# Kernel tuning notes

Measured on AMD Instinct MI355X. Metric: run time of the kernel, lower is better.

## Reference

```python
import jax
import jax.numpy as jnp
from jax import lax


D_MODEL = 1024
BATCH = 8
SEQ = 8192
DEPTH = 1

GRID_W = 64
CTX_LEN = 256
D_MIX = D_MODEL
GLA_WIDTH = D_MIX // 2
GLA_HEADS = 4
GLA_DV = GLA_WIDTH // GLA_HEADS
GLA_DK = GLA_DV // 2
GLA_QK = GLA_HEADS * GLA_DK
GLA_LOWRANK = 16
GLA_TAU = 16.0
GLA_CHUNK = 64
SC_WIDTH = D_MIX - GLA_WIDTH
D_FF = 2816
EPS = 1e-6

COL_K = 0
COL_V = COL_K + GLA_QK
COL_AF = COL_V + GLA_WIDTH
COL_AB = COL_AF + GLA_LOWRANK
COL_Q = COL_AB + GLA_LOWRANK
COL_OG = COL_Q + GLA_QK
COL_SB = COL_OG + GLA_WIDTH
COL_SC = COL_SB + SC_WIDTH
COL_SX = COL_SC + SC_WIDTH
D_IN = COL_SX + SC_WIDTH


def rmsnorm(x, g):
    xf = x.astype(jnp.float32)
    y = xf * lax.rsqrt(jnp.mean(xf * xf, axis=-1, keepdims=True) + EPS)
    return (y * g.astype(jnp.float32)).astype(x.dtype)


def adaln(cond, w, b):
    return jax.nn.silu(cond) @ w + b


def modulate(h, shift, scale):
    return h * (1.0 + scale) + shift


def flip(a):
    return a[:, ::-1]


def gate_logdecay(a_low, w, b):
    a = (a_low @ w + b).astype(jnp.float32)
    return (jax.nn.log_sigmoid(a) / GLA_TAU).reshape(a.shape[0], a.shape[1], GLA_HEADS, GLA_DK)


def gla_inputs(p, w_af, b_af, w_ab, b_ab):
    bsz, t, _ = p.shape
    k = p[..., COL_K:COL_V].reshape(bsz, t, GLA_HEADS, GLA_DK)
    v = p[..., COL_V:COL_AF].reshape(bsz, t, GLA_HEADS, GLA_DV)
    g_f = gate_logdecay(p[..., COL_AF:COL_AB], w_af, b_af)
    g_b = gate_logdecay(p[..., COL_AB:COL_Q], w_ab, b_ab)
    return k, v, g_f, g_b


def gla_final_state(k, v, g):
    b = jnp.cumsum(g.astype(jnp.float32), axis=1)
    w = jnp.exp(b[:, -1:] - b)
    return jnp.einsum('bthk,bthv->bhkv', k.astype(jnp.float32) * w, v.astype(jnp.float32))


def gla_chunked(q, k, v, g, s0, strict):
    bsz, t, h, dk = q.shape
    dv = v.shape[-1]
    n = t // GLA_CHUNK

    def chunks(a):
        a = a.astype(jnp.float32).reshape(bsz, n, GLA_CHUNK, h, a.shape[-1])
        return jnp.moveaxis(a, 1, 0)

    pos = jnp.arange(GLA_CHUNK)
    mask = (pos[None, :] < pos[:, None]) if strict else (pos[None, :] <= pos[:, None])
    mask = mask[None, :, :, None, None]

    def step(s, inp):
        qc, kc, vc, gc = inp
        b = jnp.cumsum(gc, axis=1)
        o_inter = jnp.einsum('bihk,bhkv->bihv', qc * jnp.exp(b), s)
        decay = jnp.exp(jnp.where(mask, b[:, :, None] - b[:, None, :], -jnp.inf))
        att = jnp.einsum('bihk,bjhk,bijhk->bijh', qc, kc, decay)
        o_intra = jnp.einsum('bijh,bjhv->bihv', att, vc)
        b_last = b[:, -1]
        s_new = s * jnp.exp(b_last)[..., None] + jnp.einsum('bjhk,bjhv->bhkv', kc * jnp.exp(b_last[:, None] - b), vc)
        return s_new, o_inter + o_intra

    _, o = lax.scan(step, s0.astype(jnp.float32), (chunks(q), chunks(k), chunks(v), chunks(g)))
    return jnp.moveaxis(o, 0, 1).reshape(bsz, t, h, dv).astype(v.dtype)


def dwconv_row(u, w, b, rows, width):
    bsz, t, ch = u.shape
    up = jnp.pad(u.reshape(bsz, rows, width, ch), ((0, 0), (0, 0), (1, 1), (0, 0)))
    y = w[0] * up[:, :, :-2] + w[1] * up[:, :, 1:-1] + w[2] * up[:, :, 2:] + b
    return y.reshape(bsz, t, ch)


def dwconv_grid(u, w, b, rows, width):
    bsz, t, ch = u.shape
    up = jnp.pad(u.reshape(bsz, rows, width, ch), ((0, 0), (1, 1), (1, 1), (0, 0)))
    y = b
    for dr in range(3):
        for dc in range(3):
            y = y + w[dr, dc] * up[:, dr:dr + rows, dc:dc + width]
    return y.reshape(bsz, t, ch)


def token_mixers(p, s_f, s_b, rows, width, w_af, b_af, w_ab, b_ab, g_head, w_sc, b_sc):
    bsz, t, _ = p.shape
    k, v, g_f, g_b = gla_inputs(p, w_af, b_af, w_ab, b_ab)
    q = p[..., COL_Q:COL_OG].reshape(bsz, t, GLA_HEADS, GLA_DK) * (GLA_DK ** -0.5)
    og = p[..., COL_OG:COL_SB]
    o_f = gla_chunked(q, k, v, g_f, s_f, False)
    o_b = flip(gla_chunked(flip(q), flip(k), flip(v), flip(g_b), s_b, True))
    o_gla = rmsnorm(o_f + o_b, g_head).reshape(bsz, t, GLA_WIDTH) * jax.nn.silu(og)
    sb = p[..., COL_SB:COL_SC]
    sc = p[..., COL_SC:COL_SX]
    sx = p[..., COL_SX:D_IN]
    o_sc = sb * dwconv_row(sc * sx, w_sc, b_sc, rows, width)
    return jnp.concatenate([o_gla, o_sc], axis=-1)


def conv_ffn(h, rows, width, w_up, w_cf, b_cf, w_down):
    u, gate = jnp.split(h @ w_up, 2, axis=-1)
    u = dwconv_grid(u, w_cf, b_cf, rows, width)
    return (jax.nn.silu(u) * gate) @ w_down


def setup_inputs(seed: int = 0) -> dict:
    key = jax.random.key(seed)
    ks = jax.random.split(key, 24)

    def nrm(k, shape, s):
        return jax.random.normal(k, shape, jnp.float32) * s

    L = DEPTH
    return {
        'x': nrm(ks[0], (BATCH, SEQ, D_MODEL), 1.0),
        'c': nrm(ks[1], (BATCH, D_MODEL), 1.0),
        'ctx': nrm(ks[2], (BATCH, CTX_LEN, D_MODEL), 1.0),
        'c_ctx': nrm(ks[3], (D_MODEL,), 1.0),
        'w_ada': nrm(ks[4], (L, D_MODEL, 6 * D_MODEL), D_MODEL ** -0.5),
        'b_ada': nrm(ks[5], (L, 6 * D_MODEL), 0.01),
        'g_pre_mix': 1.0 + nrm(ks[6], (L, D_MODEL), 0.05),
        'g_post_mix': 1.0 + nrm(ks[7], (L, D_MODEL), 0.05),
        'g_pre_ffn': 1.0 + nrm(ks[8], (L, D_MODEL), 0.05),
        'g_post_ffn': 1.0 + nrm(ks[9], (L, D_MODEL), 0.05),
        'w_in': nrm(ks[10], (L, D_MODEL, D_IN), D_MODEL ** -0.5),
        'w_af': nrm(ks[11], (L, GLA_LOWRANK, GLA_QK), GLA_LOWRANK ** -0.5),
        'b_af': nrm(ks[12], (L, GLA_QK), 0.1),
        'w_ab': nrm(ks[13], (L, GLA_LOWRANK, GLA_QK), GLA_LOWRANK ** -0.5),
        'b_ab': nrm(ks[14], (L, GLA_QK), 0.1),
        'g_head': 1.0 + nrm(ks[15], (L, GLA_DV), 0.05),
        'w_sc': nrm(ks[16], (L, 3, SC_WIDTH), 0.5),
        'b_sc': nrm(ks[17], (L, SC_WIDTH), 0.01),
        'w_out': nrm(ks[18], (L, D_MIX, D_MODEL), D_MIX ** -0.5),
        'w_up': nrm(ks[19], (L, D_MODEL, 2 * D_FF), D_MODEL ** -0.5),
        'w_cf': nrm(ks[20], (L, 3, 3, D_FF), 1.0 / 3.0),
        'b_cf': nrm(ks[21], (L, D_FF), 0.01),
        'w_down': nrm(ks[22], (L, D_FF, D_MODEL), D_FF ** -0.5),
    }


def reference(x, c, ctx, c_ctx, w_ada, b_ada, g_pre_mix, g_post_mix, g_pre_ffn, g_post_ffn,
              w_in, w_af, b_af, w_ab, b_ab, g_head, w_sc, b_sc, w_out, w_up, w_cf, b_cf, w_down):
    rows = x.shape[1] // GRID_W
    ctx_len = ctx.shape[1]
    for i in range(DEPTH):
        update_ctx = i + 1 < DEPTH
        sh1, sc1, gt1, sh2, sc2, gt2 = jnp.split(adaln(c, w_ada[i], b_ada[i])[:, None, :], 6, axis=-1)
        csh1, csc1, cgt1, csh2, csc2, cgt2 = jnp.split(adaln(c_ctx, w_ada[i], b_ada[i]), 6, axis=-1)
        gla_p = (w_af[i], b_af[i], w_ab[i], b_ab[i])

        hc = modulate(rmsnorm(ctx, g_pre_mix[i]), csh1, csc1)
        pc = hc @ (w_in[i] if update_ctx else w_in[i][:, :COL_Q])
        kc, vc, gfc, gbc = gla_inputs(pc, *gla_p)
        s_f = gla_final_state(kc, vc, gfc)
        s_b = gla_final_state(flip(kc), flip(vc), flip(gbc))

        hx = modulate(rmsnorm(x, g_pre_mix[i]), sh1, sc1)
        yx = token_mixers(hx @ w_in[i], s_f, s_b, rows, GRID_W, *gla_p, g_head[i], w_sc[i], b_sc[i])
        x = x + gt1 * rmsnorm(yx @ w_out[i], g_post_mix[i])

        hx = modulate(rmsnorm(x, g_pre_ffn[i]), sh2, sc2)
        x = x + gt2 * rmsnorm(conv_ffn(hx, rows, GRID_W, w_up[i], w_cf[i], b_cf[i], w_down[i]), g_post_ffn[i])

        if update_ctx:
            zero_state = jnp.zeros_like(s_f)
            yc = token_mixers(pc, zero_state, zero_state, 1, ctx_len, *gla_p, g_head[i], w_sc[i], b_sc[i])
            ctx = ctx + cgt1 * rmsnorm(yc @ w_out[i], g_post_mix[i])
            hc = modulate(rmsnorm(ctx, g_pre_ffn[i]), csh2, csc2)
            ctx = ctx + cgt2 * rmsnorm(conv_ffn(hc, 1, ctx_len, w_up[i], w_cf[i], b_cf[i], w_down[i]), g_post_ffn[i])
    return x
```

## Files before the change

### kernel.hip

```cpp
#include <hip/hip_runtime.h>
#include <hip/hip_cooperative_groups.h>
#include <cstdio>
#include <cstdint>
namespace pg8 {
#define PG8_LAS __attribute__((address_space(3)))
typedef unsigned short bf16_t;
typedef short bf16x8 __attribute__((ext_vector_type(8)));
typedef float f32x4 __attribute__((ext_vector_type(4)));
typedef unsigned u32x4 __attribute__((ext_vector_type(4)));
constexpr int BM = 256, BK = 64, HALF = 128, HTB = HALF * BK * 2  , STAGE_BYTES = 8 * HTB, NXCD = 8, WGM = 4;

__host__ __device__ __forceinline__ int lds_byte(int r, int c) { const int st = (r >> 4) * 2 + (c >> 5), rr = r & 15, cc = c & 31, ob = rr * 64 + cc * 2; return st * 1024 + (ob ^ (((ob >> 9) & 1) << 5)); }
__host__ __device__ __forceinline__ void stage_rc(int b, int& R, int& C) { const int st = b / 1024, sb = b % 1024, swz = sb ^ (((sb >> 9) & 1) << 5); R = (st >> 1) * 16 + swz / 64; C = (st & 1) * 32 + (swz % 64) / 2; }
__host__ __device__ __forceinline__ int perm32(int rho) { const int n = rho >> 4, i = rho & 15; return 8 * (i >> 2) + 4 * n + (i & 3); }

struct Unit { int pm, pn; };
struct Gemm { const bf16_t* A; const bf16_t* Bt; int M, N, K; };

struct StaticOrder {
    int nM, nN, nwg, G, c;
    __host__ __device__ void init(int M, int N, int G_, int c_) { nM = M / BM; nN = N / BM; nwg = nM * nN; G = G_; c = c_; }
    __host__ __device__ bool next(int i, Unit& u) const {
        const long L = (long)i * G + c; if (L >= nwg) return false;
        int wgid = (int)L; { const int q = nwg / NXCD, r = nwg % NXCD, xcd = wgid % NXCD, off = wgid / NXCD; wgid = (xcd < r ? xcd * (q + 1) : r * (q + 1) + (xcd - r) * q) + off; }
// ... 255 lines not shown
    }
    { const size_t n16 = (size_t)(DINP - DIN) * D * 2 / 16; v4u* z = (v4u*)(WinT + (size_t)DIN * D);
      for (size_t i = (size_t)blockIdx.x * NTHR + tid; i < n16; i += (size_t)gridDim.x * NTHR) z[i] = (v4u){0u, 0u, 0u, 0u}; }
}
__device__ __forceinline__ void phase_mod(const Args& A, LAS unsigned char* lds, int tid) {
    unsigned char* ws = A.ws;
    float* mod = (float*)(ws + WS_MOD);
    LAS float* sil = (LAS float*)lds;
    LAS float* red = (LAS float*)(lds + 9 * 1024 * 4);
    const float* w_ada = A.in[4]; const float* b_ada = A.in[5];
    bool have = false;
    for (int item = blockIdx.x; item < 6 * D / 32; item += gridDim.x) {
        if (!have) {
            for (int i = tid; i < 9 * 1024; i += NTHR) { const float v = i < 8 * 1024 ? A.in[1][i] : A.in[3][i - 8 * 1024]; sil[i] = silu(v); }
            have = true;
        }
        __syncthreads();
        const int col = tid & 31, ks = tid >> 5, n = item * 32 + col;
        float acc[9];
#pragma unroll
        for (int r = 0; r < 9; ++r) acc[r] = 0.f;
#pragma unroll 16
        for (int i = 0; i < 64; ++i) { const int k = ks * 64 + i; const float w = w_ada[(size_t)k * (6 * D) + n];
#pragma unroll
            for (int r = 0; r < 9; ++r) acc[r] += sil[r * 1024 + k] * w; }
#pragma unroll
        for (int r = 0; r < 9; ++r) red[(ks * 9 + r) * 32 + col] = acc[r];
        __syncthreads();
        if (tid < 9 * 32) { const int r = tid >> 5, c2 = tid & 31; float s = b_ada[item * 32 + c2];
#pragma unroll
            for (int k2 = 0; k2 < 16; ++k2) s += red[(k2 * 9 + r) * 32 + c2];
            mod[r * (6 * D) + item * 32 + c2] = s; }
        __syncthreads();
    }
}

__device__ __forceinline__ void store_bf16x4(bf16* p, f32x4 v) { v2u o; o.x = pk2(v[0], v[1]); o.y = pk2(v[2], v[3]); *(v2u*)p = o; }
__device__ __forceinline__ f32x4 load_bf16x4(const bf16* p) { const v2u r = *(const v2u*)p; f32x4 v; v[0] = bf2f(r.x & 0xffffu); v[1] = bf2f(r.x >> 16); v[2] = bf2f(r.y & 0xffffu); v[3] = bf2f(r.y >> 16); return v; }
__device__ __forceinline__ float sumsq4(f32x4 v) { return (v[0] * v[0] + v[1] * v[1]) + (v[2] * v[2] + v[3] * v[3]); }

__device__ __forceinline__ void phase_rows1(const Args& A, int lane, int wave) {
    const float* mod = (const float*)(A.ws + WS_MOD); bf16* HX = (bf16*)(A.ws + WS_A); const float* g = A.in[6];
    const int gw = blockIdx.x * 8 + wave, NGW = gridDim.x * 8;
    for (int r0 = gw; r0 < MROWS; r0 += 2 * NGW) {
        int rr[2]; bool ok[2]; const float* src[2]; const float* m[2]; f32x4 v[2][4]; float s[2];
#pragma unroll
        for (int u = 0; u < 2; ++u) { const int r = r0 + u * NGW; ok[u] = r < MROWS; rr[u] = ok[u] ? r : r0;
            src[u] = rr[u] < NTOK ? A.in[0] + (size_t)rr[u] * D : A.in[2] + (size_t)(rr[u] - NTOK) * D; m[u] = mod + (size_t)(rr[u] < NTOK ? (rr[u] >> 13) : 8) * (6 * D); }
#pragma unroll
        for (int u = 0; u < 2; ++u) { s[u] = 0.f;
#pragma unroll
            for (int j = 0; j < 4; ++j) v[u][j] = ((const f32x4*)src[u])[lane + 64 * j]; }
#pragma unroll
        for (int u = 0; u < 2; ++u) {
#pragma unroll
            for (int j = 0; j < 4; ++j) s[u] += sumsq4(v[u][j]);
            const float rstd = rsqrtf(wave_sum(s[u]) * (1.f / D) + EPS);
            if (ok[u]) {
#pragma unroll
                for (int j = 0; j < 4; ++j) { const int col = 4 * (lane + 64 * j);
                    const f32x4 g4 = *(const f32x4*)(g + col), sh = *(const f32x4*)(m[u] + col), sc = *(const f32x4*)(m[u] + D + col);
                    const f32x4 y = v[u][j] * rstd * g4; store_bf16x4(HX + (size_t)rr[u] * D + col, y * (sc + 1.f) + sh); } } }
    }
}
__device__ __forceinline__ void phase_rows2(const Args& A, int lane, int wave) {
    const float* mod = (const float*)(A.ws + WS_MOD); const bf16* T1 = (const bf16*)(A.ws + WS_B); bf16* HX = (bf16*)(A.ws + WS_A); bf16* X1 = (bf16*)(A.ws + WS_X1);
    const float* gpost = A.in[7]; const float* gpre = A.in[8];
    const int gw = blockIdx.x * 8 + wave, NGW = gridDim.x * 8;
    for (int r0 = gw; r0 < NTOK; r0 += 2 * NGW) {
        int rr[2]; bool ok[2]; f32x4 t[2][4], xv[2][4];
#pragma unroll
        for (int u = 0; u < 2; ++u) { const int r = r0 + u * NGW; ok[u] = r < NTOK; rr[u] = ok[u] ? r : r0;
#pragma unroll
            for (int j = 0; j < 4; ++j) { const int col = 4 * (lane + 64 * j); t[u][j] = load_bf16x4(T1 + (size_t)rr[u] * D + col); xv[u][j] = *(const f32x4*)(A.in[0] + (size_t)rr[u] * D + col); } }
#pragma unroll
        for (int u = 0; u < 2; ++u) { const float* m = mod + (size_t)(rr[u] >> 13) * (6 * D);
            float s = 0.f;
#pragma unroll
            for (int j = 0; j < 4; ++j) s += sumsq4(t[u][j]);
            const float rstd = rsqrtf(wave_sum(s) * (1.f / D) + EPS);
            float s2 = 0.f;
#pragma unroll
            for (int j = 0; j < 4; ++j) { const int col = 4 * (lane + 64 * j);
                const f32x4 g4 = *(const f32x4*)(gpost + col), gt = *(const f32x4*)(m + 2 * D + col);
                xv[u][j] = xv[u][j] + gt * (t[u][j] * rstd * g4); s2 += sumsq4(xv[u][j]);
                if (ok[u]) store_bf16x4(X1 + (size_t)rr[u] * D + col, xv[u][j]); }
            const float rstd2 = rsqrtf(wave_sum(s2) * (1.f / D) + EPS);
            if (ok[u]) {
#pragma unroll
                for (int j = 0; j < 4; ++j) { const int col = 4 * (lane + 64 * j);
                    const f32x4 g4 = *(const f32x4*)(gpre + col), sh = *(const f32x4*)(m + 3 * D + col), sc = *(const f32x4*)(m + 4 * D + col);
                    const f32x4 y = xv[u][j] * rstd2 * g4; store_bf16x4(HX + (size_t)rr[u] * D + col, y * (sc + 1.f) + sh); } } }
    }
}
__device__ __forceinline__ void phase_rows3(const Args& A, int lane, int wave) {
    const float* mod = (const float*)(A.ws + WS_MOD); const bf16* T2 = (const bf16*)(A.ws + WS_A); const bf16* X1 = (const bf16*)(A.ws + WS_X1); const float* gpost = A.in[9];
    const int gw = blockIdx.x * 8 + wave, NGW = gridDim.x * 8;
    for (int r0 = gw; r0 < NTOK; r0 += 2 * NGW) {
        int rr[2]; bool ok[2]; f32x4 t[2][4], xv[2][4];
#pragma unroll
        for (int u = 0; u < 2; ++u) { const int r = r0 + u * NGW; ok[u] = r < NTOK; rr[u] = ok[u] ? r : r0;
#pragma unroll
            for (int j = 0; j < 4; ++j) { const int col = 4 * (lane + 64 * j); t[u][j] = load_bf16x4(T2 + (size_t)rr[u] * D + col); xv[u][j] = load_bf16x4(X1 + (size_t)rr[u] * D + col); } }
#pragma unroll
        for (int u = 0; u < 2; ++u) { const float* m = mod + (size_t)(rr[u] >> 13) * (6 * D);
            float s = 0.f;
#pragma unroll
            for (int j = 0; j < 4; ++j) s += sumsq4(t[u][j]);
            const float rstd = rsqrtf(wave_sum(s) * (1.f / D) + EPS);
            if (ok[u]) {
#pragma unroll
                for (int j = 0; j < 4; ++j) { const int col = 4 * (lane + 64 * j);
                    const f32x4 g4 = *(const f32x4*)(gpost + col), gt = *(const f32x4*)(m + 5 * D + col);
                    *(f32x4*)(A.out + (size_t)rr[u] * D + col) = xv[u][j] + gt * (t[u][j] * rstd * g4); } } }
    }
}

constexpr int QS = 136, VS = 136, SSS = 136, AS = 72, KS = 72, ALS_STR = 40;
static_assert(VS == 136 && SSS == 136, "frag_tr4_136 hard-codes the row stride");
constexpr int L_QQ = 0;
constexpr int L_KK = L_QQ + 64 * QS * 2;
constexpr int L_VL = L_KK + 64 * QS * 2;
constexpr int L_SS = L_VL + 64 * VS * 2;
constexpr int L_AT = L_SS + 128 * SSS * 2;
constexpr int L_AL = L_AT + 64 * AS * 2;
constexpr int L_TOT = L_AL + 64 * 32 * 4;
constexpr int L_RS = L_TOT + 2 * 8 * 64 * 4;
constexpr int L_KR = L_RS + 512;
constexpr int L_QR = L_KR + 64 * KS * 2;
constexpr int L_KF = L_QQ, L_KB = L_KK;
static_assert(L_QR + 64 * KS * 2 <= LDS_STAGE, "GLA LDS");

struct GPre { v2u al; v4u q, k, v[2], s[4]; };
__device__ __forceinline__ void g_load_common(GPre& R, const bf16* P, size_t row0, int h, int tid) {
    const int s_tok = tid >> 3, s_c = tid & 7; const bf16* pr = P + (row0 + s_tok) * DINP;
    R.al = *(const v2u*)(pr + PC_AL + s_c * 4);
    R.k = *(const v4u*)(pr + PC_HEAD + h * PC_HSTRIDE + PC_K + s_c * 8);
#pragma unroll
    for (int i = 0; i < 2; ++i) { const int id = tid + NTHR * i, tok = id >> 4, ch = id & 15; R.v[i] = *(const v4u*)(P + (row0 + tok) * DINP + PC_HEAD + h * PC_HSTRIDE + PC_V + ch * 8); }
}
__device__ __forceinline__ void g_stage_common(const GPre& R, LAS unsigned char* lds, int tid) {
    LAS float* ALs = (LAS float*)(lds + L_AL); LAS bf16* KR = (LAS bf16*)(lds + L_KR); LAS bf16* VL = (LAS bf16*)(lds + L_VL);
    const int s_tok = tid >> 3, s_c = tid & 7;
    *(LAS v2u*)((LAS bf16*)ALs + s_tok * ALS_STR + s_c * 4) = R.al;
    *(LAS v4u*)(KR + s_tok * KS + s_c * 8) = R.k;
#pragma unroll
    for (int i = 0; i < 2; ++i) { const int id = tid + NTHR * i, tok = id >> 4, ch = id & 15; *(LAS v4u*)(VL + tok * VS + ch * 8) = R.v[i]; }
}
__device__ __forceinline__ void g_load_wfrag(const Args& A, int h, int dir, int nt, int lane, bf16x8& wfrag, float& bias) {
    const int g = lane >> 4, col = h * 64 + 16 * nt + (lane & 15);
    const float* w = dir ? A.in[13] : A.in[11];
    const bool live = dir ? (g >= 2) : (g < 2);
#pragma unroll
    for (int j = 0; j < 8; ++j) { const int r = (8 * g + j) & 15; const float v = live ? w[r * 256 + col] : 0.f; wfrag[j] = (short)f2bf(v); }
    bias = (dir ? A.in[14] : A.in[12])[col];
}
__device__ __forceinline__ void gla_gates(LAS unsigned char* lds, int lane, int dir, const bf16x8 wfrag, float bias, float (&Bc)[4][4], float& all) {
    const LAS bf16* ALb = (const LAS bf16*)(lds + L_AL);
    const int g = lane >> 4, li = lane & 15;
    float tot[4];
#pragma unroll
    for (int mt = 0; mt < 4; ++mt) {
        f32x4 acc = {bias, bias, bias, bias};
        acc = MFMA16(frag_row(ALb, ALS_STR, 16 * mt, 0, lane), wfrag, acc);
#pragma unroll
        for (int j = 0; j < 4; ++j) Bc[mt][j] = logsig2(acc[j]) * (1.f / 16.f);
        if (dir == 0) {
#pragma unroll
            for (int j = 1; j < 4; ++j) Bc[mt][j] += Bc[mt][j - 1];
            const float T = Bc[mt][3]; float sc = T;
            const float t1 = __shfl_up(sc, 16); sc += (g >= 1) ? t1 : 0.f;
            const float t2 = __shfl_up(sc, 32); sc += (g >= 2) ? t2 : 0.f;
            tot[mt] = __shfl(sc, 48 + li);
            const float ex = sc - T;
#pragma unroll
            for (int j = 0; j < 4; ++j) Bc[mt][j] += ex;
        } else {
#pragma unroll
            for (int j = 2; j >= 0; --j) Bc[mt][j] += Bc[mt][j + 1];
            const float T = Bc[mt][0]; float sc = T;
            const float t1 = __shfl_down(sc, 16); sc += (g <= 2) ? t1 : 0.f;
            const float t2 = __shfl_down(sc, 32); sc += (g <= 1) ? t2 : 0.f;
            tot[mt] = __shfl(sc, li);
            const float ex = sc - T;
#pragma unroll
            for (int j = 0; j < 4; ++j) Bc[mt][j] += ex;
        }
    }
    all = (tot[0] + tot[1]) + (tot[2] + tot[3]);
    if (dir == 0) { float off = 0.f;
#pragma unroll
        for (int mt = 0; mt < 4; ++mt) {
#pragma unroll
            for (int j = 0; j < 4; ++j) Bc[mt][j] += off;
            off += tot[mt]; }
    } else { float off = 0.f;
#pragma unroll
        for (int mt = 3; mt >= 0; --mt) {
#pragma unroll
            for (int j = 0; j < 4; ++j) Bc[mt][j] += off;
            off += tot[mt]; }
    }
}

__device__ __forceinline__ void g1_decode(int item, int& h, int& b, size_t& row0, int& nf, int& nb) {
    h = item & 3; const int cidx = (item >> 2) % NCH; b = item / (4 * NCH);
    row0 = cidx < 4 ? (size_t)NTOK + b * CTXL + cidx * 64 : (size_t)b * T + (cidx - 4) * 64;
    nf = cidx; nb = cidx < 4 ? 3 - cidx : 135 - cidx;
}
__device__ __forceinline__ void phase_g1(const Args& A, LAS unsigned char* lds, int tid, int lane, int wave) {
    const bf16* P = (const bf16*)(A.ws + WS_B); bf16* ST = (bf16*)(A.ws + WS_ST); float* DEC = (float*)(A.ws + WS_DEC);
    LAS bf16* KF = (LAS bf16*)(lds + L_KF); LAS bf16* KBk = (LAS bf16*)(lds + L_KB); LAS bf16* VL = (LAS bf16*)(lds + L_VL); LAS bf16* KR = (LAS bf16*)(lds + L_KR);
    const int NIT = NB * NCH * 4, gdir = wave >> 2, gnt = wave & 3;
    int hw = -1; bf16x8 wfrag = {0, 0, 0, 0, 0, 0, 0, 0}; float gbias = 0.f;
    GPre R;
    { int h, b, nf, nb; size_t row0; if ((int)blockIdx.x < NIT) { g1_decode(blockIdx.x, h, b, row0, nf, nb); g_load_common(R, P, row0, h, tid); } }
    for (int item = blockIdx.x; item < NIT; item += gridDim.x) {
        int h, b, nf, nb; size_t row0; g1_decode(item, h, b, row0, nf, nb);
        if (h != hw) { hw = h; g_load_wfrag(A, h, gdir, gnt, lane, wfrag, gbias); }
        g_stage_common(R, lds, tid);
        if (item + (int)gridDim.x < NIT) { int h2, b2, nf2, nb2; size_t row2; g1_decode(item + gridDim.x, h2, b2, row2, nf2, nb2); g_load_common(R, P, row2, h2, tid); }
        __syncthreads();
        float Bc[4][4], all;
        gla_gates(lds, lane, gdir, wfrag, gbias, Bc, all);
        { const int g4 = lane >> 4, dkc = 16 * gnt + (lane & 15); LAS bf16* Kd = gdir ? KBk : KF;
#pragma unroll
          for (int mt = 0; mt < 4; ++mt)
#pragma unroll
              for (int j = 0; j < 4; ++j) { const int tok = 16 * mt + 4 * g4 + j; const float kv = bf2f(KR[tok * KS + dkc]); Kd[tok * KS + dkc] = f2bf(kv * fexp2(all - Bc[mt][j])); }
          if (g4 == 0) DEC[((size_t)((b * 2 + gdir) * 4 + h) * NCH + (gdir ? nb : nf)) * 64 + dkc] = fexp2(all); }
        __syncthreads();
        { const int dir = wave >> 2, mt = wave & 3, g = lane >> 4;
          const LAS bf16* Kh = dir ? KBk : KF;
          const bf16x8 a0 = frag_tr(Kh, KS, 0, 16 * mt, lane), a1 = frag_tr(Kh, KS, 32, 16 * mt, lane);
          bf16* dst = ST + ((size_t)((b * 2 + dir) * 4 + h) * NCH + (dir ? nb : nf)) * 8192;
#pragma unroll
          for (int hf = 0; hf < 2; ++hf) { bf16x8 b0[4], b1[4]; frag_tr4_136(VL, 0, 64 * hf, lane, b0); frag_tr4_136(VL, 32, 64 * hf, lane, b1);
#pragma unroll
              for (int t = 0; t < 4; ++t) { const int nt = 4 * hf + t; f32x4 acc = {0.f, 0.f, 0.f, 0.f};
                  acc = MFMA16(a0, b0[t], acc); acc = MFMA16(a1, b1[t], acc);
#pragma unroll
                  for (int j = 0; j < 4; ++j) dst[(16 * mt + 4 * g + j) * 128 + 16 * nt + (lane & 15)] = f2bf(acc[j]); } } }
        __syncthreads();
    }
}

__device__ __forceinline__ void phase_g2(const Args& A, int tid) {
    bf16* ST = (bf16*)(A.ws + WS_ST); const float* DEC = (const float*)(A.ws + WS_DEC);
    for (int gt = blockIdx.x * NTHR + tid; gt < 64 * 2048; gt += gridDim.x * NTHR) {
        const int seq = gt >> 11, e = (gt & 2047) * 4, dk = e >> 7;
        bf16* base = ST + (size_t)seq * NCH * 8192 + e; const float* dec = DEC + (size_t)seq * NCH * 64 + dk;
        f32x4 S = {0.f, 0.f, 0.f, 0.f};
#pragma unroll 1
        for (int n0 = 0; n0 < NCH; n0 += 33) {
            v2u raw[33]; float d[33];
#pragma unroll
            for (int u = 0; u < 33; ++u) { raw[u] = *(const v2u*)(base + (size_t)(n0 + u) * 8192); d[u] = dec[(n0 + u) * 64]; }
#pragma unroll
            for (int u = 0; u < 33; ++u) {
                if (n0 + u >= 4) store_bf16x4(base + (size_t)(n0 + u) * 8192, S);
                f32x4 L; L[0] = bf2f(raw[u].x & 0xffffu); L[1] = bf2f(raw[u].x >> 16); L[2] = bf2f(raw[u].y & 0xffffu); L[3] = bf2f(raw[u].y >> 16);
                S = S * d[u] + L; }
        }
    }
}

__device__ __forceinline__ void phase_sconv(const Args& A, int tid) {
    const bf16* P = (const bf16*)(A.ws + WS_B); bf16* Y = (bf16*)(A.ws + WS_A); const float* w_sc = A.in[16]; const float* b_sc = A.in[17];
    const int gtid = blockIdx.x * NTHR + tid, ch = (gtid & 63) * 8;
    float w0[8], w1[8], w2[8], bs[8];
#pragma unroll
    for (int e = 0; e < 8; ++e) { w0[e] = w_sc[ch + e]; w1[e] = w_sc[512 + ch + e]; w2[e] = w_sc[1024 + ch + e]; bs[e] = b_sc[ch + e]; }
    const v4u zero = {0u, 0u, 0u, 0u};
    for (int it = gtid; it < (NTOK / 4) * 64; it += gridDim.x * NTHR) {
        const int tgp = it >> 6, c0 = (tgp & 15) * 4; const size_t tok0 = (size_t)tgp * 4;
        v4u C[6], X[6], SB[4];
#pragma unroll
        for (int i = 0; i < 6; ++i) { const int col = c0 + i - 1; const bool ok = col >= 0 && col < 64; const bf16* pr = P + (long)(tok0 + i - 1) * DINP;
            C[i] = ok ? *(const v4u*)(pr + COL_SC + ch) : zero; X[i] = ok ? *(const v4u*)(pr + COL_SX + ch) : zero; }
#pragma unroll
        for (int i = 0; i < 4; ++i) SB[i] = *(const v4u*)(P + (tok0 + i) * DINP + COL_SB + ch);
#pragma unroll
        for (int i = 0; i < 4; ++i) { v4u o;
#pragma unroll
            for (int e2 = 0; e2 < 4; ++e2) { float r2[2];
#pragma unroll
                for (int hh = 0; hh < 2; ++hh) { const int e = 2 * e2 + hh, sh = 16 * hh;
                    const float zm = bf2f((C[i][e2] >> sh) & 0xffffu) * bf2f((X[i][e2] >> sh) & 0xffffu), z0 = bf2f((C[i + 1][e2] >> sh) & 0xffffu) * bf2f((X[i + 1][e2] >> sh) & 0xffffu),
                                zp = bf2f((C[i + 2][e2] >> sh) & 0xffffu) * bf2f((X[i + 2][e2] >> sh) & 0xffffu);
                    r2[hh] = bf2f((SB[i][e2] >> sh) & 0xffffu) * (w0[e] * zm + w1[e] * z0 + w2[e] * zp + bs[e]); }
                o[e2] = pk2(r2[0], r2[1]); }
            *(v4u*)(Y + (tok0 + i) * D + 512 + ch) = o; }
    }
}

__device__ __forceinline__ void g3_load(GPre& R, const bf16* P, const bf16* ST, int item, int tid) {
    const int h = item & 3, lc = (item >> 2) & 127, b = item >> 9; const size_t row0 = (size_t)b * T + lc * 64; const int nf = 4 + lc, nb = 4 + 127 - lc;
    g_load_common(R, P, row0, h, tid);
    R.q = *(const v4u*)(P + (row0 + (tid >> 3)) * DINP + PC_HEAD + h * PC_HSTRIDE + PC_Q + (tid & 7) * 8);
#pragma unroll
    for (int i = 0; i < 4; ++i) { const int id = tid + NTHR * i, dirr = id >> 10, rem = id & 1023, r = rem >> 4, ch = rem & 15;
        R.s[i] = *(const v4u*)(ST + ((size_t)((b * 2 + dirr) * 4 + h) * NCH + (dirr ? nb : nf)) * 8192 + r * 128 + ch * 8); }
}
__device__ __forceinline__ void phase_g3(const Args& A, LAS unsigned char* lds, int tid0, int lane0, int wave) {
    const bf16* P = (const bf16*)(A.ws + WS_B); const bf16* ST = (const bf16*)(A.ws + WS_ST); bf16* Y = (bf16*)(A.ws + WS_A);
    LAS bf16* QQ = (LAS bf16*)(lds + L_QQ); LAS bf16* KK = (LAS bf16*)(lds + L_KK); LAS bf16* VL = (LAS bf16*)(lds + L_VL);
    LAS bf16* SS = (LAS bf16*)(lds + L_SS); LAS bf16* AT = (LAS bf16*)(lds + L_AT); LAS float* RS = (LAS float*)(lds + L_RS);
    LAS bf16* KR = (LAS bf16*)(lds + L_KR); LAS bf16* QR = (LAS bf16*)(lds + L_QR);
    const float* g_head = A.in[15];
    const int NIT = NB * 128 * 4;
    const int mt = wave & 3, ntb = (wave >> 2) * 4;
    const int gdir = wave >> 2, gnt = wave & 3;
    int hw = -1; bf16x8 wfrag = {0, 0, 0, 0, 0, 0, 0, 0}; float gbias = 0.f;
    float gh[4];
#pragma unroll
    for (int t = 0; t < 4; ++t) gh[t] = g_head[16 * (ntb + t) + (tid0 & 15)];
    GPre R;
    if ((int)blockIdx.x < NIT) g3_load(R, P, ST, blockIdx.x, tid0);
    for (int item = blockIdx.x; item < NIT; item += gridDim.x) {
        const int h = item & 3, lc = (item >> 2) & 127, b = item >> 9;
        const size_t row0 = (size_t)b * T + lc * 64;
        if (h != hw) { hw = h; g_load_wfrag(A, h, gdir, gnt, tid0 & 63, wfrag, gbias); }
        int tid = tid0; asm volatile("" : "+v"(tid));
        const int lane = tid & 63, g = lane >> 4, li = lane & 15;
        g_stage_common(R, lds, tid);
        *(LAS v4u*)(QR + (tid >> 3) * KS + (tid & 7) * 8) = R.q;
#pragma unroll
        for (int i = 0; i < 4; ++i) { const int id = tid + NTHR * i, dirr = id >> 10, rem = id & 1023, r = rem >> 4, ch = rem & 15; *(LAS v4u*)(SS + (dirr * 64 + r) * SSS + ch * 8) = R.s[i]; }
        if (item + (int)gridDim.x < NIT) g3_load(R, P, ST, item + gridDim.x, tid);
        __syncthreads();
        float Bc[4][4], all;
        gla_gates(lds, lane, gdir, wfrag, gbias, Bc, all);
        { const int dkc = 16 * gnt + li;
#pragma unroll
          for (int mt2 = 0; mt2 < 4; ++mt2)
#pragma unroll
              for (int j = 0; j < 4; ++j) { const int tok = 16 * mt2 + 4 * g + j;
                  const float qv = bf2f(QR[tok * KS + dkc]) * 0.125f, kv = bf2f(KR[tok * KS + dkc]);
                  QQ[tok * QS + gdir * 64 + dkc] = f2bf(qv * fexp2(Bc[mt2][j])); KK[tok * QS + gdir * 64 + dkc] = f2bf(kv * fexp2(-Bc[mt2][j])); } }
        unsigned ogr[4][4];
#pragma unroll
        for (int j = 0; j < 4; ++j)
#pragma unroll
            for (int t = 0; t < 4; ++t) ogr[j][t] = P[(row0 + 16 * mt + 4 * g + j) * DINP + PC_HEAD + h * PC_HSTRIDE + PC_OG + 16 * (ntb + t) + li];
        __syncthreads();
#pragma unroll
        for (int tt = 0; tt < 2; ++tt) { const int id = 2 * wave + tt, mt2 = id >> 2, nt = id & 3;
            f32x4 accF = {0.f, 0.f, 0.f, 0.f}, accB = {0.f, 0.f, 0.f, 0.f};
#pragma unroll
            for (int ks = 0; ks < 2; ++ks) { accF = MFMA16(frag_row(QQ, QS, 16 * mt2, 32 * ks, lane), frag_row(KK, QS, 16 * nt, 32 * ks, lane), accF);
                                             accB = MFMA16(frag_row(QQ, QS, 16 * mt2, 64 + 32 * ks, lane), frag_row(KK, QS, 16 * nt, 64 + 32 * ks, lane), accB); }
#pragma unroll
            for (int j = 0; j < 4; ++j) { const int ii = 16 * mt2 + 4 * g + j, jj = 16 * nt + li; AT[ii * AS + jj] = f2bf(jj <= ii ? accF[j] : accB[j]); } }
        __syncthreads();
        f32x4 acc[4];
#pragma unroll
        for (int t = 0; t < 4; ++t) acc[t] = (f32x4){0.f, 0.f, 0.f, 0.f};
#pragma unroll
        for (int ks = 0; ks < 2; ++ks) { const bf16x8 a = frag_row(AT, AS, 16 * mt, 32 * ks, lane); bf16x8 bb[4]; frag_tr4_136(VL, 32 * ks, 16 * ntb, lane, bb);
#pragma unroll
            for (int t = 0; t < 4; ++t) acc[t] = MFMA16(a, bb[t], acc[t]); }
#pragma unroll
        for (int ks = 0; ks < 4; ++ks) { const bf16x8 a = frag_row(QQ, QS, 16 * mt, 32 * ks, lane); bf16x8 bb[4]; frag_tr4_136(SS, 32 * ks, 16 * ntb, lane, bb);
#pragma unroll
            for (int t = 0; t < 4; ++t) acc[t] = MFMA16(a, bb[t], acc[t]); }
#pragma unroll
        for (int j = 0; j < 4; ++j) { float sq = 0.f;
#pragma unroll
            for (int t = 0; t < 4; ++t) sq += acc[t][j] * acc[t][j];
            sq += __shfl_xor(sq, 1); sq += __shfl_xor(sq, 2); sq += __shfl_xor(sq, 4); sq += __shfl_xor(sq, 8);
            if (li == 0) RS[(wave >> 2) * 64 + 16 * mt + 4 * g + j] = sq; }
        __syncthreads();
#pragma unroll
        for (int j = 0; j < 4; ++j) { const int row = 16 * mt + 4 * g + j; const float rstd = rsqrtf((RS[row] + RS[64 + row]) * (1.f / 128.f) + EPS);
#pragma unroll
            for (int t = 0; t < 4; ++t) { const int dv = 16 * (ntb + t) + li;
                Y[(row0 + row) * D + h * 128 + dv] = f2bf(acc[t][j] * rstd * gh[t] * silu(bf2f(ogr[j][t]))); } }
    }
}

__device__ __forceinline__ f32x2 bf2f2(unsigned w) { f32x2 r; r.x = __uint_as_float(w << 16); r.y = __uint_as_float(w & 0xffff0000u); return r; }
__device__ __forceinline__ void phase_conv(const Args& A, int tid) {
    const bf16* Uu = (const bf16*)(A.ws + WS_B); bf16* Ug = (bf16*)(A.ws + WS_UG); const float* w_cf = A.in[20]; const float* b_cf = A.in[21];
    constexpr int NU = (DFF / 256) * NB * 128;
    const int u0 = (int)((long)blockIdx.x * NU / gridDim.x), u1 = (int)((long)(blockIdx.x + 1) * NU / gridDim.x);
    const int c8l = tid & 31, cg = tid >> 5, c0 = 4 * cg;
    int cbw = -1; f32x2 w[9][4], bias[4];
#pragma unroll
    for (int k = 0; k < 9; ++k)
#pragma unroll
        for (int e = 0; e < 4; ++e) w[k][e] = (f32x2){0.f, 0.f};
#pragma unroll
    for (int e = 0; e < 4; ++e) bias[e] = (f32x2){0.f, 0.f};
    const v4u zero = {0u, 0u, 0u, 0u};
    for (int u = u0; u < u1; ++u) {
        const int cb = u >> 10, br = u & 1023, b = br >> 7, r = br & 127, ch = cb * 256 + c8l * 8;
        if (cb != cbw) { cbw = cb;
#pragma unroll
            for (int k = 0; k < 9; ++k) { const f32x4 wa = *(const f32x4*)(w_cf + k * DFF + ch), wb = *(const f32x4*)(w_cf + k * DFF + ch + 4);
                w[k][0] = (f32x2){wa[0], wa[1]}; w[k][1] = (f32x2){wa[2], wa[3]}; w[k][2] = (f32x2){wb[0], wb[1]}; w[k][3] = (f32x2){wb[2], wb[3]}; }
            const f32x4 ba = *(const f32x4*)(b_cf + ch), bb = *(const f32x4*)(b_cf + ch + 4);
            bias[0] = (f32x2){ba[0], ba[1]}; bias[1] = (f32x2){ba[2], ba[3]}; bias[2] = (f32x2){bb[0], bb[1]}; bias[3] = (f32x2){bb[2], bb[3]}; }
        const long tok0 = (long)b * T + r * 64;
        v4u X[3][6], gv[4];
#pragma unroll
        for (int dr = 0; dr < 3; ++dr) { const bool rv = (r + dr - 1 >= 0) && (r + dr - 1 < 128);
#pragma unroll
            for (int dc = 0; dc < 6; ++dc) { const int col = c0 + dc - 1; const bool ok = rv && col >= 0 && col < 64;
                X[dr][dc] = ok ? *(const v4u*)(Uu + (tok0 + (dr - 1) * 64 + col) * DFF + ch) : zero; } }
#pragma unroll
        for (int i = 0; i < 4; ++i) gv[i] = *(const v4u*)(Ug + (tok0 + c0 + i) * DFF + ch);
        f32x2 y[4][4];
#pragma unroll
        for (int i = 0; i < 4; ++i)
#pragma unroll
            for (int e2 = 0; e2 < 4; ++e2) y[i][e2] = bias[e2];
#pragma unroll
        for (int dr = 0; dr < 3; ++dr)
#pragma unroll
            for (int dc = 0; dc < 6; ++dc)
#pragma unroll
                for (int e2 = 0; e2 < 4; ++e2) { const f32x2 xv = bf2f2(X[dr][dc][e2]);
#pragma unroll
                    for (int t = 0; t < 3; ++t) { const int i = dc - t; if (i >= 0 && i < 4) y[i][e2] = y[i][e2] + w[dr * 3 + t][e2] * xv; } }
#pragma unroll
        for (int i = 0; i < 4; ++i) { v4u o;
#pragma unroll
            for (int e2 = 0; e2 < 4; ++e2) { const f32x2 gte = bf2f2(gv[i][e2]); const f32x2 yy = y[i][e2];
                f32x2 ex; ex.x = __builtin_amdgcn_exp2f(yy.x * -1.44269504f); ex.y = __builtin_amdgcn_exp2f(yy.y * -1.44269504f);
                const f32x2 den = ex + 1.0f; f32x2 rc; rc.x = __builtin_amdgcn_rcpf(den.x); rc.y = __builtin_amdgcn_rcpf(den.y);
                const f32x2 res = yy * rc * gte;
                o[e2] = pk2(res.x, res.y); }
            *(v4u*)(Ug + (tok0 + c0 + i) * DFF + ch) = o; }
    }
}

#define XB_TMO      128
#define XB_XCNT(j)  (256  + 64 * (j))
#define XB_XSUB(j)  (1280 + 64 * (j))
#define XB_XGEN(j)  (2304 + 64 * (j))
#define XB_TOP      3328
#define XB_TOPGEN   3392
#define XCD_BAR_WORDS 3456
#define XB_SPIN_CAP (1u << 18)

__device__ __forceinline__ unsigned xb_ld(unsigned* p)              { return __hip_atomic_load(p, __ATOMIC_RELAXED, __HIP_MEMORY_SCOPE_AGENT); }
__device__ __forceinline__ unsigned xb_add(unsigned* p, unsigned v) { return __hip_atomic_fetch_add(p, v, __ATOMIC_RELAXED, __HIP_MEMORY_SCOPE_AGENT); }
__device__ __forceinline__ unsigned xb_xcc_id() { return (unsigned)__builtin_amdgcn_s_getreg((3 << 11) | 20) & 0xFu; }
#define XB_SPIN(cond, bar) do { unsigned _sp = 0; while (cond) { __builtin_amdgcn_s_sleep(1); \
    if ((++_sp & 255u) == 0u) { if (xb_ld(&(bar)[XB_TMO])) break; if (_sp > XB_SPIN_CAP) { atomicAdd(&(bar)[XB_TMO], 1u); break; } } } } while (0)

struct XcdBarrier {
    unsigned* bar; unsigned x;
    volatile LAS unsigned* st;
};

__device__ __forceinline__ XcdBarrier xcd_barrier_post(unsigned* bar, volatile LAS unsigned* st) {
    XcdBarrier b; b.bar = bar; b.x = xb_xcc_id(); b.st = st;
    if (threadIdx.x == 0) (void)xb_add(&bar[XB_XCNT(b.x)], 1u);
    return b;
}
__device__ __forceinline__ void xcd_barrier_complete(unsigned* bar, unsigned x, unsigned& nloc, unsigned& nx) {
    const unsigned G = gridDim.x * gridDim.y * gridDim.z;
    unsigned sum, cnt, mine, sp = 0u;
    for (;;) {
        sum = 0u; cnt = 0u; mine = 0u;
#pragma unroll
        for (unsigned j = 0; j < 16; ++j) { const unsigned c = xb_ld(&bar[XB_XCNT(j)]); sum += c; cnt += (c > 0u) ? 1u : 0u; mine = (j == x) ? c : mine; }
        if (sum == G) break;
        __builtin_amdgcn_s_sleep(1);
        if ((++sp & 255u) == 0u) { if (xb_ld(&bar[XB_TMO])) break; if (sp > XB_SPIN_CAP) { atomicAdd(&bar[XB_TMO], 1u); break; } }
    }
    nloc = mine > 0u ? mine : 1u; nx = cnt > 0u ? cnt : 1u;
}

__device__ __forceinline__ void xcd_barrier(const XcdBarrier& b) {
    asm volatile("s_waitcnt vmcnt(0)" ::: "memory");
    __syncthreads();
    if (threadIdx.x == 0) {
        unsigned* bar = b.bar;
        __builtin_amdgcn_s_waitcnt(0);
        unsigned nloc = b.st[0], nx = b.st[1];
        if (nloc == 0u) { xcd_barrier_complete(bar, b.x, nloc, nx); b.st[0] = nloc; b.st[1] = nx; }
        const unsigned old = xb_add(&bar[XB_XSUB(b.x)], 1u);
        const unsigned gen = old / nloc;
        if (old + 1u == (gen + 1u) * nloc) {
            __builtin_amdgcn_fence(__ATOMIC_RELEASE, "agent");
            asm volatile("s_waitcnt vmcnt(0)" ::: "memory");
            const unsigned og = xb_add(&bar[XB_TOP], 1u);
            const unsigned tg = og / nx;
            if (og + 1u == (tg + 1u) * nx) xb_add(&bar[XB_TOPGEN], 1u);
            else XB_SPIN(xb_ld(&bar[XB_TOPGEN]) == tg, bar);
            __builtin_amdgcn_fence(__ATOMIC_ACQUIRE, "agent");
            xb_add(&bar[XB_XGEN(b.x)], 1u);
            asm volatile("s_waitcnt vmcnt(0)" ::: "memory");
        } else {
            XB_SPIN(xb_ld(&bar[XB_XGEN(b.x)]) == gen, bar);
            __builtin_amdgcn_fence(__ATOMIC_ACQUIRE, "agent");
            asm volatile("s_waitcnt vmcnt(0)" ::: "memory");
        }
    }
    __syncthreads();
}


__global__ void __launch_bounds__(NTHR, 2) fwd_mega(Args A) {
    extern __shared__ __attribute__((aligned(16))) unsigned char lds_raw[];
    LAS unsigned char* lds = (LAS unsigned char*)lds_raw;
    cg::grid_group grid = cg::this_grid();
#define PH_IDS() int tid = threadIdx.x; asm volatile("" : "+v"(tid)); const int lane = tid & 63, wave = __builtin_amdgcn_readfirstlane(tid >> 6); (void)lane; (void)wave
    unsigned char* ws = A.ws;
    const int G = gridDim.x, c = blockIdx.x;

    volatile LAS unsigned* bst = (volatile LAS unsigned*)(lds + LDS_STAGE);
    if (threadIdx.x < 16) bst[threadIdx.x] = 0u;
    unsigned* barw = (unsigned*)(ws + WS_BAR);
    __syncthreads();
    XcdBarrier bar = xcd_barrier_post(barw, bst);
    if (A.out == nullptr) grid.sync();
    { PH_IDS(); phase_mod(A, lds, tid); }
    xcd_barrier(bar);
#define SEAM() xcd_barrier(bar)
    if (__builtin_amdgcn_readfirstlane(threadIdx.x >> 6) & 1) { { PH_IDS(); phase_wprep(A, lds, tid, lane, wave); } { PH_IDS(); phase_rows1(A, lane, wave); } }
    else                                                      { { PH_IDS(); phase_rows1(A, lane, wave); } { PH_IDS(); phase_wprep(A, lds, tid, lane, wave); } }
    SEAM();
    {
        pg8::Gemm g{(const bf16*)(ws + WS_A), (const bf16*)(ws + WS_WIN), MROWS, DINP, D}; pg8::StaticOrder S; S.init(MROWS, DINP, G, c);
        pg8::EpiStore E{(bf16*)(ws + WS_B), DINP, 0, 0};
        pg8::gemm_phase<pg8::EpiStore, pg8::StaticOrder, false, true>(lds, g, S, E);
    }
    SEAM();
    { PH_IDS(); phase_g1(A, lds, tid, lane, wave); }
    SEAM();
    { PH_IDS(); phase_g2(A, tid); }
    { PH_IDS(); phase_sconv(A, tid); }
    SEAM();
    { PH_IDS(); phase_g3(A, lds, tid, lane, wave); }
    SEAM();
    {
        pg8::Gemm g{(const bf16*)(ws + WS_A), (const bf16*)(ws + WS_WOUT), NTOK, D, D}; pg8::StaticOrder S; S.init(NTOK, D, G, c);
        pg8::EpiStore E{(bf16*)(ws + WS_B), D, 0, 0};
        pg8::gemm_phase<pg8::EpiStore, pg8::StaticOrder, false, true>(lds, g, S, E);
    }
    SEAM();
    { PH_IDS(); phase_rows2(A, lane, wave); }
    SEAM();
    {
        pg8::Gemm g{(const bf16*)(ws + WS_A), (const bf16*)(ws + WS_WUP), NTOK, 2 * DFF, D}; pg8::StaticOrder S; S.init(NTOK, 2 * DFF, G, c);
        pg8::EpiStore E{(bf16*)(ws + WS_B), DFF, DFF, (size_t)NTOK * DFF};
        pg8::gemm_phase<pg8::EpiStore, pg8::StaticOrder, false, true>(lds, g, S, E);
    }
    SEAM();
    { PH_IDS(); phase_conv(A, tid); }
    SEAM();
    {
        pg8::Gemm g{(const bf16*)(ws + WS_UG), (const bf16*)(ws + WS_WDN), NTOK, D, DFF}; pg8::StaticOrder S; S.init(NTOK, D, G, c);
        pg8::EpiStore E{(bf16*)(ws + WS_A), D, 0, 0};
        pg8::gemm_phase<pg8::EpiStore, pg8::StaticOrder, false, true>(lds, g, S, E);
    }
    SEAM();
    { PH_IDS(); phase_rows3(A, lane, wave); }
}

extern "C" void kernel_launch(void* const* d_in, const int* in_sizes, int n_in, void* d_out, int out_size, void* d_ws, size_t ws_size, hipStream_t stream) {
    static int grid = 0;
    if (grid == 0) {
        if (n_in != 23 || ws_size < WS_END) { fprintf(stderr, "kernel_launch: unexpected n_in %d or ws_size %zu (< %zu)\n", n_in, ws_size, (size_t)WS_END); grid = -1; return; }
        int dev = 0, cus = 0, per_cu = 0;
        (void)hipGetDevice(&dev); (void)hipDeviceGetAttribute(&cus, hipDeviceAttributeMultiprocessorCount, dev);
        (void)hipFuncSetAttribute((const void*)fwd_mega, hipFuncAttributeMaxDynamicSharedMemorySize, LDS_BYTES);
        (void)hipOccupancyMaxActiveBlocksPerMultiprocessor(&per_cu, (const void*)fwd_mega, NTHR, LDS_BYTES);
        (void)per_cu;
        grid = cus;
        (void)hipGetLastError();
    }
    if (grid < 0) return;
    Args a{};
    for (int i = 0; i < 23; ++i) a.in[i] = (const float*)d_in[i];
    a.out = (float*)d_out; a.ws = (unsigned char*)d_ws;
    (void)hipMemsetAsync((unsigned char*)d_ws + WS_BAR, 0, XCD_BAR_WORDS * sizeof(unsigned), stream);
    void* args[] = {&a};
    hipError_t e = hipLaunchCooperativeKernel((const void*)fwd_mega, dim3(grid), dim3(NTHR), args, LDS_BYTES, stream);
    if (e != hipSuccess) fprintf(stderr, "cooperative launch failed: %s (grid %d)\n", hipGetErrorString(e), grid);
}
```

Measured before the change: 2.438 ms.

## Fuse short-conv token mixer into GLA output phase g3

Moves the short-convolution mixer work (previously its own phase after g2) into the g3 GLA output loop. Each g3 item iteration now also loads and computes two tokens of the short-conv channel slice, overlapping those loads with the GLA LDS and MFMA work. The fused path is enabled only when the grid size makes the per-item token mapping cover all tokens exactly, otherwise the old separate phase runs. This removes a separate streaming pass but adds register pressure and global traffic to the g3 loop, and sconv no longer shares a barrier interval with g2.

```diff
diff --git a/kernel.hip b/kernel.hip
--- a/kernel.hip
+++ b/kernel.hip
@@ -581,7 +581,7 @@
     for (int i = 0; i < 4; ++i) { const int id = tid + NTHR * i, dirr = id >> 10, rem = id & 1023, r = rem >> 4, ch = rem & 15;
         R.s[i] = *(const v4u*)(ST + ((size_t)((b * 2 + dirr) * 4 + h) * NCH + (dirr ? nb : nf)) * 8192 + r * 128 + ch * 8); }
 }
-__device__ __forceinline__ void phase_g3(const Args& A, LAS unsigned char* lds, int tid0, int lane0, int wave) {
+__device__ __forceinline__ void phase_g3(const Args& A, LAS unsigned char* lds, int tid0, int lane0, int wave, bool sc_embed) {
     const bf16* P = (const bf16*)(A.ws + WS_B); const bf16* ST = (const bf16*)(A.ws + WS_ST); bf16* Y = (bf16*)(A.ws + WS_A);
     LAS bf16* QQ = (LAS bf16*)(lds + L_QQ); LAS bf16* KK = (LAS bf16*)(lds + L_KK); LAS bf16* VL = (LAS bf16*)(lds + L_VL);
     LAS bf16* SS = (LAS bf16*)(lds + L_SS); LAS bf16* AT = (LAS bf16*)(lds + L_AT); LAS float* RS = (LAS float*)(lds + L_RS);
@@ -594,6 +594,8 @@
     float gh[4];
 #pragma unroll
     for (int t = 0; t < 4; ++t) gh[t] = g_head[16 * (ntb + t) + (tid0 & 15)];
+    const float* w_sc = A.in[16]; const float* b_sc = A.in[17];
+    const int sc_gt = blockIdx.x * NTHR + tid0, sc_ch = (sc_gt & 63) * 8;
     GPre R;
     if ((int)blockIdx.x < NIT) g3_load(R, P, ST, blockIdx.x, tid0);
     for (int item = blockIdx.x; item < NIT; item += gridDim.x) {
@@ -622,6 +624,18 @@
         for (int j = 0; j < 4; ++j)
 #pragma unroll
             for (int t = 0; t < 4; ++t) ogr[j][t] = P[(row0 + 16 * mt + 4 * g + j) * DINP + PC_HEAD + h * PC_HSTRIDE + PC_OG + 16 * (ntb + t) + li];
+        const int sc_tp = (((item - (int)blockIdx.x) / (int)gridDim.x) * ((int)gridDim.x * NTHR) + sc_gt) >> 6; const size_t sc_tok0 = (size_t)sc_tp * 2; const int sc_c0 = (sc_tp * 2) & 63;
+        v4u scC[4], scX[4], scB[2]; f32x4 scW[8];
+        if (sc_embed) {
+#pragma unroll
+            for (int i = 0; i < 4; ++i) { const int col = sc_c0 + i - 1; const bool ok = col >= 0 && col < 64; const bf16* pr = P + (long)(sc_tok0 + i - 1) * DINP;
+                scC[i] = ok ? *(const v4u*)(pr + COL_SC + sc_ch) : (v4u){0u, 0u, 0u, 0u}; scX[i] = ok ? *(const v4u*)(pr + COL_SX + sc_ch) : (v4u){0u, 0u, 0u, 0u}; }
+#pragma unroll
+            for (int i = 0; i < 2; ++i) scB[i] = *(const v4u*)(P + (sc_tok0 + i) * DINP + COL_SB + sc_ch);
+#pragma unroll
+            for (int k = 0; k < 3; ++k) { scW[2 * k] = *(const f32x4*)(w_sc + 512 * k + sc_ch); scW[2 * k + 1] = *(const f32x4*)(w_sc + 512 * k + sc_ch + 4); }
+            scW[6] = *(const f32x4*)(b_sc + sc_ch); scW[7] = *(const f32x4*)(b_sc + sc_ch + 4);
+        }
         __syncthreads();
 #pragma unroll
         for (int tt = 0; tt < 2; ++tt) { const int id = 2 * wave + tt, mt2 = id >> 2, nt = id & 3;
@@ -655,6 +669,18 @@
 #pragma unroll
             for (int t = 0; t < 4; ++t) { const int dv = 16 * (ntb + t) + li;
                 Y[(row0 + row) * D + h * 128 + dv] = f2bf(acc[t][j] * rstd * gh[t] * silu(bf2f(ogr[j][t]))); } }
+        if (sc_embed) {
+#pragma unroll
+            for (int i = 0; i < 2; ++i) { v4u o;
+#pragma unroll
+                for (int e2 = 0; e2 < 4; ++e2) { float r2[2];
+#pragma unroll
+                    for (int hh = 0; hh < 2; ++hh) { const int e = 2 * e2 + hh, sh = 16 * hh;
+                        const float zm = bf2f((scC[i][e2] >> sh) & 0xffffu) * bf2f((scX[i][e2] >> sh) & 0xffffu), z0 = bf2f((scC[i + 1][e2] >> sh) & 0xffffu) * bf2f((scX[i + 1][e2] >> sh) & 0xffffu),
+                                    zp = bf2f((scC[i + 2][e2] >> sh) & 0xffffu) * bf2f((scX[i + 2][e2] >> sh) & 0xffffu);
+                        r2[hh] = bf2f((scB[i][e2] >> sh) & 0xffffu) * (scW[e >> 2][e & 3] * zm + scW[2 + (e >> 2)][e & 3] * z0 + scW[4 + (e >> 2)][e & 3] * zp + scW[6 + (e >> 2)][e & 3]); }
+                    o[e2] = pk2(r2[0], r2[1]); }
+                *(v4u*)(Y + (sc_tok0 + i) * D + 512 + sc_ch) = o; } }
     }
 }
 
@@ -790,6 +816,7 @@
 #define PH_IDS() int tid = threadIdx.x; asm volatile("" : "+v"(tid)); const int lane = tid & 63, wave = __builtin_amdgcn_readfirstlane(tid >> 6); (void)lane; (void)wave
     unsigned char* ws = A.ws;
     const int G = gridDim.x, c = blockIdx.x;
+    const bool sc_embed = (G * NTHR * 16 == (NTOK / 2) * 64);
 
     volatile LAS unsigned* bst = (volatile LAS unsigned*)(lds + LDS_STAGE);
     if (threadIdx.x < 16) bst[threadIdx.x] = 0u;
@@ -812,9 +839,9 @@
     { PH_IDS(); phase_g1(A, lds, tid, lane, wave); }
     SEAM();
     { PH_IDS(); phase_g2(A, tid); }
-    { PH_IDS(); phase_sconv(A, tid); }
-    SEAM();
-    { PH_IDS(); phase_g3(A, lds, tid, lane, wave); }
+    if (!sc_embed) { PH_IDS(); phase_sconv(A, tid); }
+    SEAM();
+    { PH_IDS(); phase_g3(A, lds, tid, lane, wave, sc_embed); }
     SEAM();
     {
         pg8::Gemm g{(const bf16*)(ws + WS_A), (const bf16*)(ws + WS_WOUT), NTOK, D, D}; pg8::StaticOrder S; S.init(NTOK, D, G, c);
```

Result: no change. 2.405 ms, median of 2 (-1.4%).
